# Optimization experiments

Hardware: AMD Instinct MI355X
Metric: run time of the kernel (lower is better)

Reference implementation:

```python
"""Hybrid bidirectional encoder layer (parallel head groups, Hymba-style) applied to two request groups with shared weights.

Inputs:
  x_prompt (BATCH, SEQ, D_MODEL), x_sample (DEC_BATCH, DEC_SEQ, D_MODEL)
  c_prompt (BATCH, D_MODEL), c_sample (DEC_BATCH, D_MODEL)  per-sequence conditioning vectors
  weights stacked over DEPTH layers.
Outputs: (y_prompt (BATCH, SEQ, D_MODEL), y_sample (DEC_BATCH, DEC_SEQ, D_MODEL)).

Per layer: adaLN(c) -> shift/scale/gate; h = RMSNorm_pre(x)*(1+scale)+shift; one combined input
projection split into [pool | q | k | v | gate]; branch A = multi-scale centred mean pooling minus token,
per-group linear, per-channel scale; branch B = bidirectional retention (forward + backward chunkwise
scans with separate learned multi-scale decays, rotary q/k, per-head group norm); concat * SiLU(gate);
one output projection; RMSNorm_post; x + gate * post.
"""
import jax, jax.numpy as jnp
from jax import lax
import numpy as np

D_MODEL = 1024
BATCH = 8
SEQ = 8192
DEPTH = 1
DEC_BATCH = 8
DEC_SEQ = 4096

D_MIX = 2 * D_MODEL
D_POOL = D_MIX // 2
D_RET = D_MIX - D_POOL
POOL_WINDOWS = (2, 4, 8, 16)
N_POOL_GROUPS = len(POOL_WINDOWS)
POOL_GROUP = D_POOL // N_POOL_GROUPS
N_RET_HEADS = 8
RET_HEAD_DIM = D_RET // N_RET_HEADS
CHUNK = 128
ROPE_BASE = 10000.0
NORM_EPS = 1e-6
D_IN = D_POOL + 3 * D_RET + D_MIX


def rms_norm(x, g):
    xf = x.astype(jnp.float32)
    y = xf * lax.rsqrt(jnp.mean(xf * xf, axis=-1, keepdims=True) + NORM_EPS)
    return (y * g.astype(jnp.float32)).astype(x.dtype)


def multiscale_pool(u, w_grp, scale):
    """u: (B, S, D_POOL) -> (B, S, D_POOL) float32. Centred mean over [t-w/2, t+w/2) minus token."""
    B, S, _ = u.shape
    uf = u.astype(jnp.float32).reshape(B, S, N_POOL_GROUPS, POOL_GROUP)
    cs = jnp.concatenate([jnp.zeros((B, 1, N_POOL_GROUPS, POOL_GROUP), jnp.float32),
                          jnp.cumsum(uf, axis=1)], axis=1)
    t = np.arange(S)
    outs = []
    for g, w in enumerate(POOL_WINDOWS):
        lo = np.clip(t - w // 2, 0, S)
        hi = np.clip(t + w // 2, 0, S)
        csg = cs[:, :, g]
        win_sum = jnp.take(csg, hi, axis=1) - jnp.take(csg, lo, axis=1)
        mean = win_sum / jnp.asarray(hi - lo, jnp.float32)[None, :, None]
        outs.append(mean - uf[:, :, g])
    p = jnp.stack(outs, axis=2)
    p = jnp.einsum('bsgc,gcd->bsgd', p, w_grp.astype(jnp.float32)).reshape(B, S, D_POOL)
    return p * scale.astype(jnp.float32)


def rope(x, pos):
    """x: (B, H, S, d) float32, pos: (S,) float32."""
    half = x.shape[-1] // 2
    freqs = ROPE_BASE ** (-jnp.arange(half, dtype=jnp.float32) / half)
    ang = pos[:, None] * freqs[None, :]
    cos, sin = jnp.cos(ang), jnp.sin(ang)
    x1, x2 = x[..., :half], x[..., half:]
    return jnp.concatenate([x1 * cos - x2 * sin, x2 * cos + x1 * sin], axis=-1)


def log_decay(a):
    """gamma = 1 - 2^-a per head; returns log gamma (float32)."""
    return jnp.log1p(-jnp.exp2(-a.astype(jnp.float32)))


def chunk_retention(q, k, v, log_gamma, strict):
    """Chunkwise-recurrent retention o_t = sum_{s<=t (or s<t)} gamma^{t-s} (q_t.k_s) v_s.
    q, k, v: (B, H, S, d) float32; log_gamma: (H,)."""
    B, H, S, d = q.shape
    n = S // CHUNK
    to_chunks = lambda t: jnp.moveaxis(t.reshape(B, H, n, CHUNK, d), 2, 0)
    idx = jnp.arange(CHUNK, dtype=jnp.float32)
    diff = idx[:, None] - idx[None, :]
    mask = diff > 0 if strict else diff >= 0
    lg = log_gamma[:, None, None]
    D = jnp.where(mask[None], jnp.exp(jnp.where(mask, diff, 0.0)[None] * lg), 0.0)
    q_decay = jnp.exp((idx + 1.0)[None, :] * log_gamma[:, None])[..., None]
    k_decay = jnp.exp((CHUNK - 1.0 - idx)[None, :] * log_gamma[:, None])[..., None]
    chunk_decay = jnp.exp(CHUNK * log_gamma)[:, None, None]

    def step(state, inp):
        qc, kc, vc = inp
        inner = jnp.einsum('bhid,bhjd->bhij', qc, kc) * D
        o = (jnp.einsum('bhij,bhjv->bhiv', inner, vc)
             + jnp.einsum('bhid,bhdv->bhiv', qc * q_decay, state))
        state = state * chunk_decay + jnp.einsum('bhjd,bhjv->bhdv', kc * k_decay, vc)
        return state, o

    state0 = jnp.zeros((B, H, d, d), jnp.float32)
    _, o = lax.scan(step, state0, (to_chunks(q), to_chunks(k), to_chunks(v)))
    return jnp.moveaxis(o, 0, 2).reshape(B, H, S, d)


def bidir_retention(q, k, v, dec_f, dec_b):
    """q, k, v: (B, S, D_RET) -> (B, S, D_RET) float32."""
    B, S, _ = q.shape
    heads = lambda t: t.reshape(B, S, N_RET_HEADS, RET_HEAD_DIM).transpose(0, 2, 1, 3).astype(jnp.float32)
    pos = jnp.arange(S, dtype=jnp.float32)
    qh = rope(heads(q), pos)
    kh = rope(heads(k), pos) * (RET_HEAD_DIM ** -0.5)
    vh = heads(v)
    rev = lambda t: jnp.flip(t, axis=2)
    o_f = chunk_retention(qh, kh, vh, log_decay(dec_f), strict=False)
    o_b = rev(chunk_retention(rev(qh), rev(kh), rev(vh), log_decay(dec_b), strict=True))
    o = o_f + o_b
    mu = jnp.mean(o, axis=-1, keepdims=True)
    var = jnp.mean(jnp.square(o - mu), axis=-1, keepdims=True)
    o = (o - mu) * lax.rsqrt(var + NORM_EPS)
    return o.transpose(0, 2, 1, 3).reshape(B, S, D_RET)


def encoder_layer(x, c, ada_w, ada_b, g_pre, g_post, w_in, pool_w, pool_scale, dec_f, dec_b, w_out):
    mod = jnp.einsum('bd,de->be', jax.nn.silu(c), ada_w) + ada_b
    shift, scale, gate = jnp.split(mod, 3, axis=-1)
    h = rms_norm(x, g_pre) * (1.0 + scale[:, None, :]) + shift[:, None, :]
    proj = jnp.einsum('bsd,de->bse', h, w_in)
    u_pool, q, k, v, z = jnp.split(
        proj, [D_POOL, D_POOL + D_RET, D_POOL + 2 * D_RET, D_POOL + 3 * D_RET], axis=-1)
    y_pool = multiscale_pool(u_pool, pool_w, pool_scale)
    y_ret = bidir_retention(q, k, v, dec_f, dec_b)
    y = jnp.concatenate([y_pool, y_ret], axis=-1) * jax.nn.silu(z.astype(jnp.float32))
    out = jnp.einsum('bse,ed->bsd', y.astype(x.dtype), w_out)
    return x + gate[:, None, :] * rms_norm(out, g_post)


def setup_inputs(seed: int = 0) -> dict:
    key = jax.random.key(seed)
    ks = jax.random.split(key, 16)
    f32 = jnp.float32
    nrm = lambda k, shape, s: jax.random.normal(k, shape, f32) * s
    base_decay = 5.0 + jnp.arange(N_RET_HEADS, dtype=f32)
    return {
        "x_prompt": nrm(ks[0], (BATCH, SEQ, D_MODEL), 1.0),
        "x_sample": nrm(ks[1], (DEC_BATCH, DEC_SEQ, D_MODEL), 1.0),
        "c_prompt": nrm(ks[2], (BATCH, D_MODEL), 1.0),
        "c_sample": nrm(ks[3], (DEC_BATCH, D_MODEL), 1.0),
        "ada_w": nrm(ks[4], (DEPTH, D_MODEL, 3 * D_MODEL), D_MODEL ** -0.5),
        "ada_b": nrm(ks[5], (DEPTH, 3 * D_MODEL), 0.02),
        "norm_pre": 1.0 + nrm(ks[6], (DEPTH, D_MODEL), 0.02),
        "norm_post": 1.0 + nrm(ks[7], (DEPTH, D_MODEL), 0.02),
        "w_in": nrm(ks[8], (DEPTH, D_MODEL, D_IN), D_MODEL ** -0.5),
        "pool_w": nrm(ks[9], (DEPTH, N_POOL_GROUPS, POOL_GROUP, POOL_GROUP), POOL_GROUP ** -0.5),
        "pool_scale": 1.0 + nrm(ks[10], (DEPTH, D_POOL), 0.02),
        "ret_decay_fwd": base_decay[None, :] + nrm(ks[11], (DEPTH, N_RET_HEADS), 0.1),
        "ret_decay_bwd": base_decay[None, :] + nrm(ks[12], (DEPTH, N_RET_HEADS), 0.1),
        "w_out": nrm(ks[13], (DEPTH, D_MIX, D_MODEL), D_MIX ** -0.5),
    }


def reference(x_prompt, x_sample, c_prompt, c_sample, ada_w, ada_b, norm_pre, norm_post,
              w_in, pool_w, pool_scale, ret_decay_fwd, ret_decay_bwd, w_out):
    y_prompt = x_prompt
    y_sample = x_sample
    for l in range(DEPTH):
        params = (ada_w[l], ada_b[l], norm_pre[l], norm_post[l], w_in[l], pool_w[l],
                  pool_scale[l], ret_decay_fwd[l], ret_decay_bwd[l], w_out[l])
        y_prompt = encoder_layer(y_prompt, c_prompt, *params)
        y_sample = encoder_layer(y_sample, c_sample, *params)
    return (y_prompt, y_sample)
```

## Files before the change

kernel.hip:

```cpp
#include <hip/hip_runtime.h>
#include <hip/hip_cooperative_groups.h>
#include <cstdio>
#include <cstdint>
namespace cg = cooperative_groups;

#define LAS __attribute__((address_space(3)))
typedef unsigned short bf16_t;
typedef short bf16x8 __attribute__((ext_vector_type(8)));
typedef float f32x4 __attribute__((ext_vector_type(4)));
typedef unsigned u32x4 __attribute__((ext_vector_type(4)));
typedef unsigned u32x2 __attribute__((ext_vector_type(2)));

constexpr int NTHR = 512, NWAVES = 8;
constexpr int DM = 1024, DIN = 6144, DMIX = 2048;
constexpr int T_P = 65536, T_S = 32768, T_ALL = 98304, S_P = 8192, S_S = 4096;
constexpr float EPS = 1e-6f;
constexpr size_t MiB = 1u << 20;
constexpr size_t WS_MOD = 0;
constexpr size_t WS_WIN = 1 * MiB;
constexpr size_t WS_WOUT = 13 * MiB;
constexpr size_t WS_PART = 17 * MiB;
constexpr size_t WS_H = 24 * MiB;
constexpr size_t WS_U = 216 * MiB;
constexpr size_t WS_Q = 408 * MiB;
// ... 261 lines not shown
#pragma unroll
                    for (int e = 0; e < 8; ++e) {
                        const float rev = fpos * cf[e]; const float fr_ = __builtin_amdgcn_fractf(rev);
                        const float sn = __builtin_amdgcn_sinf(fr_), cs = __builtin_amdgcn_cosf(fr_);
                        const float x1 = acc[ai][0][m][e >> 2][e & 3], x2 = acc[ai][1][m][e >> 2][e & 3];
                        o1[e] = (x1 * cs - x2 * sn) * scl; o2[e] = (x2 * cs + x1 * sn) * scl;
                    }
                    bf16_t* rp = base + (size_t)(pm * 256 + rl) * DM + head * 128 + dlo;
                    u32x4 w1, w2; w1.x = pk_bf16(o1[0], o1[1]); w1.y = pk_bf16(o1[2], o1[3]); w1.z = pk_bf16(o1[4], o1[5]); w1.w = pk_bf16(o1[6], o1[7]);
                    w2.x = pk_bf16(o2[0], o2[1]); w2.y = pk_bf16(o2[2], o2[3]); w2.z = pk_bf16(o2[4], o2[5]); w2.w = pk_bf16(o2[6], o2[7]);
                    *(u32x4*)rp = w1; *(u32x4*)(rp + 64) = w2;
                }
        } else if (pn < 16) {
            int b, t0, S; size_t gbase;
            if (pm < 256) { b = pm >> 5; t0 = (pm & 31) * 256; S = S_P; gbase = 0; } else { const int q = pm - 256; b = q >> 4; t0 = (q & 15) * 256; S = S_S; gbase = (size_t)64 * 128 * S_P; }
#pragma unroll
            for (int ai = 0; ai < 2; ++ai)
#pragma unroll
                for (int m = 0; m < 4; ++m) { const int head = 2 * (pn - 12) + ai, dv = wr * 64 + m * 16 + fr;
                    bf16_t* rp = VT + gbase + ((size_t)(b * 8 + head) * 128 + dv) * S + t0 + wc * 32 + 8 * fq;
#pragma unroll
                    for (int bj = 0; bj < 2; ++bj) { const f32x4 v0 = acc[ai][bj][m][0], v1 = acc[ai][bj][m][1];
                        u32x4 w; w.x = pk_bf16(v0[0], v0[1]); w.y = pk_bf16(v0[2], v0[3]); w.z = pk_bf16(v1[0], v1[1]); w.w = pk_bf16(v1[2], v1[3]);
                        *(u32x4*)(rp + bj * 128) = w; } }
        } else {
#pragma unroll
            for (int ai = 0; ai < 2; ++ai)
#pragma unroll
                for (int m = 0; m < 4; ++m) { bf16_t* rp = Z + (size_t)(pm * 256 + ai * 128 + wr * 64 + m * 16 + fr) * DMIX + (pn - 16) * 256 + wc * 32 + 8 * fq;
#pragma unroll
                    for (int bj = 0; bj < 2; ++bj) { const f32x4 v0 = acc[ai][bj][m][0], v1 = acc[ai][bj][m][1];
                        u32x4 w; w.x = pk_bf16(silu_f(v0[0]), silu_f(v0[1])); w.y = pk_bf16(silu_f(v0[2]), silu_f(v0[3])); w.z = pk_bf16(silu_f(v1[0]), silu_f(v1[1])); w.w = pk_bf16(silu_f(v1[2]), silu_f(v1[3]));
                        *(u32x4*)(rp + bj * 128) = w; } }
        }
    }
};

struct RItem { int S, m0, h, nsc, sc; const bf16_t* vt; };
__device__ __forceinline__ RItem ritem(const Ctx& F, int it) {
    RItem r;
    if (it < 2048) { const int bh = it >> 5; r.sc = it & 31; r.S = S_P; r.nsc = 32; r.h = bh & 7; r.m0 = (bh >> 3) * S_P + r.sc * 256; r.vt = F.VT + (size_t)bh * 128 * S_P + r.sc * 256; }
    else { const int q = it - 2048, bh = q >> 4; r.sc = q & 15; r.S = S_S; r.nsc = 16; r.h = bh & 7; r.m0 = T_P + (bh >> 3) * S_S + r.sc * 256; r.vt = F.VT + (size_t)64 * 128 * S_P + (size_t)bh * 128 * S_S + r.sc * 256; }
    return r;
}
__device__ __forceinline__ float log2_gamma(const float* dec, int h) { return log1pf(-exp2f(-dec[h])) * 1.4426950408889634f; }

__device__ __forceinline__ void ra_item(const Ctx& F, int it, LAS unsigned char* lds) {
    const RItem R = ritem(F, it);
    const int tid = F.tid, w = F.wave, lane = F.lane, l15 = lane & 15, g = lane >> 4;
    LAS unsigned char* Kl = lds;
    LAS unsigned char* Vl = lds + 69632;
#pragma unroll
    for (int p = 0; p < 8; ++p) { const int idx = p * NTHR + tid, row = idx >> 4, c = idx & 15;
        const u32x4 v = *(const u32x4*)(F.Kb + (size_t)(R.m0 + row) * DM + R.h * 128 + c * 8);
        LAS u32x2* d = (LAS u32x2*)(Kl + row * 264 + c * 16); d[0] = (u32x2){v.x, v.y}; d[1] = (u32x2){v.z, v.w}; }
#pragma unroll
    for (int p = 0; p < 8; ++p) { const int idx = p * NTHR + tid, row = idx >> 5, c = idx & 31;
        const u32x4 v = *(const u32x4*)(R.vt + (size_t)row * R.S + c * 8);
        *(LAS u32x4*)(Vl + row * 528 + c * 16) = v; }
    __syncthreads();
    const int dir = w >> 2, dk0 = (w & 3) * 32;
    const float lg2 = log2_gamma(dir ? F.dec_b : F.dec_f, R.h);
    f32x4 acc[2][8];
#pragma unroll
    for (int mt = 0; mt < 2; ++mt)
#pragma unroll
        for (int nt = 0; nt < 8; ++nt) acc[mt][nt] = (f32x4){0.f, 0.f, 0.f, 0.f};
    const LAS bf16_t* Ks = (const LAS bf16_t*)Kl;
#pragma unroll 2
    for (int kk = 0; kk < 8; ++kk) {
        float wj[8];
#pragma unroll
        for (int e = 0; e < 8; ++e) { const int j = 32 * kk + 8 * g + e; wj[e] = __builtin_amdgcn_exp2f(lg2 * (float)(dir ? j : 255 - j)); }
        bf16x8 af[2];
#pragma unroll
        for (int mt = 0; mt < 2; ++mt) { const int dk = dk0 + 16 * mt + l15; float t[8];
#pragma unroll
            for (int e = 0; e < 8; ++e) t[e] = __uint_as_float((unsigned)Ks[(32 * kk + 8 * g + e) * 132 + dk] << 16) * wj[e];
            u32x4 pa; pa.x = pk_bf16(t[0], t[1]); pa.y = pk_bf16(t[2], t[3]); pa.z = pk_bf16(t[4], t[5]); pa.w = pk_bf16(t[6], t[7]);
            af[mt] = __builtin_bit_cast(bf16x8, pa); }
#pragma unroll
        for (int nt = 0; nt < 8; ++nt) { const bf16x8 bfr = *(const LAS bf16x8*)(Vl + (16 * nt + l15) * 528 + (32 * kk + 8 * g) * 2);
#pragma unroll
            for (int mt = 0; mt < 2; ++mt) acc[mt][nt] = __builtin_amdgcn_mfma_f32_16x16x32_bf16(af[mt], bfr, acc[mt][nt], 0, 0, 0); }
    }
    bf16_t* kv = F.KV + (size_t)it * 32768 + dir * 16384;
#pragma unroll
    for (int mt = 0; mt < 2; ++mt)
#pragma unroll
        for (int nt = 0; nt < 8; ++nt) { const f32x4 v = acc[mt][nt]; u32x2 o; o.x = pk_bf16(v[0], v[1]); o.y = pk_bf16(v[2], v[3]);
            *(u32x2*)(kv + (16 * nt + l15) * 128 + dk0 + 16 * mt + 4 * g) = o; }
    __syncthreads();
}

__device__ __forceinline__ void pool_item(const Ctx& F, int pt) {
    const int cg8 = F.tid & 127, tq = F.tid >> 7, ch = 8 * cg8, half = 1 << (cg8 >> 5);
    const int m0 = pt * 64 + tq * 16; int b16, pos0; row_info(m0, b16, pos0);
    const int S = m0 < T_P ? S_P : S_S; const int mseq = m0 - pos0;
    const bf16_t* ub = F.U + (size_t)mseq * DM + ch;
    float ps[8];
    { const f32x4 a = *(const f32x4*)(F.pool_scale + ch), b = *(const f32x4*)(F.pool_scale + ch + 4); ps[0] = a.x; ps[1] = a.y; ps[2] = a.z; ps[3] = a.w; ps[4] = b.x; ps[5] = b.y; ps[6] = b.z; ps[7] = b.w; }
    float sum[8];
#pragma unroll
    for (int e = 0; e < 8; ++e) sum[e] = 0.f;
    { const int lo = max(pos0 - half, 0), hi = min(pos0 + half, S);
      for (int s = lo; s < hi; ++s) { const u32x4 v = *(const u32x4*)(ub + (size_t)s * DM);
          sum[0] += bf_lo(v.x); sum[1] += bf_hi(v.x); sum[2] += bf_lo(v.y); sum[3] += bf_hi(v.y); sum[4] += bf_lo(v.z); sum[5] += bf_hi(v.z); sum[6] += bf_lo(v.w); sum[7] += bf_hi(v.w); } }
    for (int r = 0; r < 16; ++r) {
        const int pos = pos0 + r;
        if (r > 0) {
            const int add = pos + half - 1, rem = pos - 1 - half;
            if (add < S) { const u32x4 v = *(const u32x4*)(ub + (size_t)add * DM);
                sum[0] += bf_lo(v.x); sum[1] += bf_hi(v.x); sum[2] += bf_lo(v.y); sum[3] += bf_hi(v.y); sum[4] += bf_lo(v.z); sum[5] += bf_hi(v.z); sum[6] += bf_lo(v.w); sum[7] += bf_hi(v.w); }
            if (rem >= 0) { const u32x4 v = *(const u32x4*)(ub + (size_t)rem * DM);
                sum[0] -= bf_lo(v.x); sum[1] -= bf_hi(v.x); sum[2] -= bf_lo(v.y); sum[3] -= bf_hi(v.y); sum[4] -= bf_lo(v.z); sum[5] -= bf_hi(v.z); sum[6] -= bf_lo(v.w); sum[7] -= bf_hi(v.w); }
        }
        const int lo = max(pos - half, 0), hi = min(pos + half, S); const float inv = 1.0f / (float)(hi - lo);
        const u32x4 c = *(const u32x4*)(ub + (size_t)pos * DM);
        bf16_t* zp = F.Z + (size_t)(mseq + pos) * DMIX + ch;
        const u32x4 z = *(const u32x4*)zp;
        float y[8];
        y[0] = (sum[0] * inv - bf_lo(c.x)) * ps[0] * bf_lo(z.x); y[1] = (sum[1] * inv - bf_hi(c.x)) * ps[1] * bf_hi(z.x);
        y[2] = (sum[2] * inv - bf_lo(c.y)) * ps[2] * bf_lo(z.y); y[3] = (sum[3] * inv - bf_hi(c.y)) * ps[3] * bf_hi(z.y);
        y[4] = (sum[4] * inv - bf_lo(c.z)) * ps[4] * bf_lo(z.z); y[5] = (sum[5] * inv - bf_hi(c.z)) * ps[5] * bf_hi(z.z);
        y[6] = (sum[6] * inv - bf_lo(c.w)) * ps[6] * bf_lo(z.w); y[7] = (sum[7] * inv - bf_hi(c.w)) * ps[7] * bf_hi(z.w);
        u32x4 o; o.x = pk_bf16(y[0], y[1]); o.y = pk_bf16(y[2], y[3]); o.z = pk_bf16(y[4], y[5]); o.w = pk_bf16(y[6], y[7]);
        *(u32x4*)zp = o;
    }
}

__device__ __forceinline__ void rb_scan(const Ctx& F) {
    for (int q = F.bid; q < 1024; q += F.G) {
        const int seq = q >> 3, dir = (q >> 2) & 1, quarter = q & 3;
        const int nsc = seq < 64 ? 32 : 16, it0 = seq < 64 ? seq * 32 : 2048 + (seq - 64) * 16, h = seq & 7;
        const float Gd = __builtin_amdgcn_exp2f(256.0f * log2_gamma(dir ? F.dec_b : F.dec_f, h));
        bf16_t* base = F.KV + (size_t)it0 * 32768 + dir * 16384 + quarter * 4096 + F.tid * 8;
        float st[8];
#pragma unroll
        for (int e = 0; e < 8; ++e) st[e] = 0.f;
        for (int s0 = 0; s0 < nsc; s0 += 4) {
            u32x4 v[4];
#pragma unroll
            for (int u = 0; u < 4; ++u) { const int sc = dir ? nsc - 1 - (s0 + u) : s0 + u; v[u] = *(const u32x4*)(base + (size_t)sc * 32768); }
#pragma unroll
            for (int u = 0; u < 4; ++u) { const int sc = dir ? nsc - 1 - (s0 + u) : s0 + u;
                u32x4 o; o.x = pk_bf16(st[0], st[1]); o.y = pk_bf16(st[2], st[3]); o.z = pk_bf16(st[4], st[5]); o.w = pk_bf16(st[6], st[7]);
                *(u32x4*)(base + (size_t)sc * 32768) = o;
                st[0] = st[0] * Gd + bf_lo(v[u].x); st[1] = st[1] * Gd + bf_hi(v[u].x); st[2] = st[2] * Gd + bf_lo(v[u].y); st[3] = st[3] * Gd + bf_hi(v[u].y);
                st[4] = st[4] * Gd + bf_lo(v[u].z); st[5] = st[5] * Gd + bf_hi(v[u].z); st[6] = st[6] * Gd + bf_lo(v[u].w); st[7] = st[7] * Gd + bf_hi(v[u].w); }
        }
    }
}

template <bool DUMMY>
__device__ __forceinline__ void rc_item(const Ctx& F, int it, LAS unsigned char* lds) {
    const RItem R = ritem(F, it);
    const int tid = F.tid, w = F.wave, lane = F.lane, l15 = lane & 15, g = lane >> 4;
    LAS unsigned char* Kl = lds;
    LAS unsigned char* Vl = lds + 69632;
    LAS float* tab = (LAS float*)(lds + 137216);
    const float lg2f = log2_gamma(F.dec_f, R.h), lg2b = log2_gamma(F.dec_b, R.h);
#pragma unroll
    for (int p = 0; p < 8; ++p) { const int idx = p * NTHR + tid, row = idx >> 4, c = idx & 15;
        *(LAS u32x4*)(Kl + row * 272 + c * 16) = *(const u32x4*)(F.Kb + (size_t)(R.m0 + row) * DM + R.h * 128 + c * 8); }
#pragma unroll
    for (int p = 0; p < 8; ++p) { const int idx = p * NTHR + tid, row = idx >> 5, c = idx & 31;
        *(LAS u32x4*)(Vl + row * 528 + c * 16) = *(const u32x4*)(R.vt + (size_t)row * R.S + c * 8); }
    tab[tid] = tid < 256 ? __builtin_amdgcn_exp2f(-lg2f * (float)tid) : __builtin_amdgcn_exp2f(lg2b * (float)(tid - 256));
    bf16x8 qf[2][4];
#pragma unroll
    for (int n2 = 0; n2 < 2; ++n2)
#pragma unroll
        for (int kk = 0; kk < 4; ++kk) qf[n2][kk] = *(const bf16x8*)(F.Q + (size_t)(R.m0 + 32 * w + 16 * n2 + l15) * DM + R.h * 128 + 32 * kk + 8 * g);
    __syncthreads();
    bf16x8 pf[8][2];
    {
        float fa[2], ba[2]; int irow[2];
#pragma unroll
        for (int n2 = 0; n2 < 2; ++n2) { irow[n2] = 32 * w + 16 * n2 + l15; fa[n2] = __builtin_amdgcn_exp2f(lg2f * (float)irow[n2]); ba[n2] = __builtin_amdgcn_exp2f(-lg2b * (float)irow[n2]); }
#pragma unroll
        for (int k2 = 0; k2 < 8; ++k2) {
            f32x4 s[2][2];
#pragma unroll
            for (int jj = 0; jj < 2; ++jj)
#pragma unroll
                for (int n2 = 0; n2 < 2; ++n2) s[jj][n2] = (f32x4){0.f, 0.f, 0.f, 0.f};
#pragma unroll
            for (int jj = 0; jj < 2; ++jj)
#pragma unroll
                for (int kk = 0; kk < 4; ++kk) { const bf16x8 a = *(const LAS bf16x8*)(Kl + (16 * (2 * k2 + jj) + l15) * 272 + (32 * kk + 8 * g) * 2);
#pragma unroll
                    for (int n2 = 0; n2 < 2; ++n2) s[jj][n2] = __builtin_amdgcn_mfma_f32_16x16x32_bf16(a, qf[n2][kk], s[jj][n2], 0, 0, 0); }
            f32x4 tf[2], tb[2];
#pragma unroll
            for (int jj = 0; jj < 2; ++jj) { tf[jj] = *(const LAS f32x4*)(tab + 32 * k2 + 16 * jj + 4 * g); tb[jj] = *(const LAS f32x4*)(tab + 256 + 32 * k2 + 16 * jj + 4 * g); }
#pragma unroll
            for (int n2 = 0; n2 < 2; ++n2) { float p[8];
#pragma unroll
                for (int jj = 0; jj < 2; ++jj)
#pragma unroll
                    for (int r = 0; r < 4; ++r) { const int j = 32 * k2 + 16 * jj + 4 * g + r; const float d = (j <= irow[n2]) ? fa[n2] * tf[jj][r] : ba[n2] * tb[jj][r]; p[4 * jj + r] = s[jj][n2][r] * d; }
                u32x4 pp; pp.x = pk_bf16(p[0], p[1]); pp.y = pk_bf16(p[2], p[3]); pp.z = pk_bf16(p[4], p[5]); pp.w = pk_bf16(p[6], p[7]);
                pf[k2][n2] = __builtin_bit_cast(bf16x8, pp); }
        }
    }
    f32x4 o[8][2];
#pragma unroll
    for (int mt = 0; mt < 8; ++mt)
#pragma unroll
        for (int n2 = 0; n2 < 2; ++n2) o[mt][n2] = (f32x4){0.f, 0.f, 0.f, 0.f};
#pragma unroll
    for (int mt = 0; mt < 8; ++mt)
#pragma unroll
        for (int k2 = 0; k2 < 8; ++k2) { const LAS unsigned char* vp = Vl + (16 * mt + l15) * 528 + (32 * k2 + 4 * g) * 2;
            const u32x2 lo = *(const LAS u32x2*)vp, hi = *(const LAS u32x2*)(vp + 32);
            const bf16x8 a = __builtin_bit_cast(bf16x8, (u32x4){lo.x, lo.y, hi.x, hi.y});
#pragma unroll
            for (int n2 = 0; n2 < 2; ++n2) o[mt][n2] = __builtin_amdgcn_mfma_f32_16x16x32_bf16(a, pf[k2][n2], o[mt][n2], 0, 0, 0); }
    __syncthreads();
    { const bf16_t* kv = F.KV + (size_t)it * 32768;
#pragma unroll
      for (int p = 0; p < 8; ++p) { const int idx = p * NTHR + tid, row = idx >> 4, c = idx & 15;
          *(LAS u32x4*)(Kl + row * 272 + c * 16) = *(const u32x4*)(kv + (size_t)idx * 8); } }
    __syncthreads();
    {
        float qfd[2], qbd[2];
#pragma unroll
        for (int n2 = 0; n2 < 2; ++n2) { const int i = 32 * w + 16 * n2 + l15; qfd[n2] = __builtin_amdgcn_exp2f(lg2f * (float)(i + 1)); qbd[n2] = __builtin_amdgcn_exp2f(lg2b * (float)(256 - i)); }
#pragma unroll
        for (int mt = 0; mt < 8; ++mt) {
            f32x4 tf[2], tb[2];
#pragma unroll
            for (int n2 = 0; n2 < 2; ++n2) { tf[n2] = (f32x4){0.f, 0.f, 0.f, 0.f}; tb[n2] = (f32x4){0.f, 0.f, 0.f, 0.f}; }
#pragma unroll
            for (int kk = 0; kk < 4; ++kk) { const LAS unsigned char* sp = Kl + (16 * mt + l15) * 272 + (32 * kk + 8 * g) * 2;
                const bf16x8 af = *(const LAS bf16x8*)sp, ab = *(const LAS bf16x8*)(sp + 34816);
#pragma unroll
                for (int n2 = 0; n2 < 2; ++n2) { tf[n2] = __builtin_amdgcn_mfma_f32_16x16x32_bf16(af, qf[n2][kk], tf[n2], 0, 0, 0); tb[n2] = __builtin_amdgcn_mfma_f32_16x16x32_bf16(ab, qf[n2][kk], tb[n2], 0, 0, 0); } }
#pragma unroll
            for (int n2 = 0; n2 < 2; ++n2) o[mt][n2] += tf[n2] * qfd[n2] + tb[n2] * qbd[n2];
        }
    }
#pragma unroll
    for (int n2 = 0; n2 < 2; ++n2) {
        float s1 = 0.f;
#pragma unroll
        for (int mt = 0; mt < 8; ++mt) s1 += (o[mt][n2][0] + o[mt][n2][1]) + (o[mt][n2][2] + o[mt][n2][3]);
        s1 += __shfl_xor(s1, 16); s1 += __shfl_xor(s1, 32);
        const float mu = s1 * (1.0f / 128.0f); float s2 = 0.f;
#pragma unroll
        for (int mt = 0; mt < 8; ++mt) { const f32x4 d = o[mt][n2] - mu; s2 += (d[0] * d[0] + d[1] * d[1]) + (d[2] * d[2] + d[3] * d[3]); }
        s2 += __shfl_xor(s2, 16); s2 += __shfl_xor(s2, 32);
        const float rs = rsqrtf(s2 * (1.0f / 128.0f) + EPS);
        bf16_t* zp = F.Z + (size_t)(R.m0 + 32 * w + 16 * n2 + l15) * DMIX + 1024 + R.h * 128 + 4 * g;
#pragma unroll
        for (int mt = 0; mt < 8; ++mt) { const u32x2 z = *(const u32x2*)(zp + 16 * mt); const f32x4 d = (o[mt][n2] - mu) * rs;
            u32x2 ov; ov.x = pk_bf16(d[0] * bf_lo(z.x), d[1] * bf_hi(z.x)); ov.y = pk_bf16(d[2] * bf_lo(z.y), d[3] * bf_hi(z.y));
            if (DUMMY) *(u32x2*)(F.U + (size_t)(R.m0 + 32 * w + 16 * n2 + l15) * DM + R.h * 128 + 4 * g + 16 * mt) = ov; else *(u32x2*)(zp + 16 * mt) = ov; }
    }
    __syncthreads();
}

struct SchedOut {
    const char* Y; const char* W; int G, c;
    __device__ __forceinline__ bool next(int i, pg8::Unit& u) const {
        int pm, pn; if (!pg8::order_next(i, G, c, T_ALL / 256, DM / 256, pm, pn)) return false;
        const size_t tstep = (size_t)256 * DMIX * 2; u.a = Y + (size_t)pm * tstep; u.b = W + (size_t)pn * tstep; u.pm = pm; u.pn = pn; return true;
    }
};
struct EpiOut {
    bf16_t* O; float* part;
    __device__ __forceinline__ void operator()(const f32x4 (&acc)[2][2][4][2], const pg8::Unit& u, int wr, int wc, int fr, int fq) const {
#pragma unroll
        for (int ai = 0; ai < 2; ++ai)
#pragma unroll
            for (int m = 0; m < 4; ++m) { const size_t row = (size_t)(u.pm * 256 + ai * 128 + wr * 64 + m * 16 + fr); bf16_t* rp = O + row * DM + u.pn * 256 + wc * 32 + 8 * fq; float ss = 0.f;
#pragma unroll
                for (int bj = 0; bj < 2; ++bj) { const f32x4 v0 = acc[ai][bj][m][0], v1 = acc[ai][bj][m][1];
                    ss += (v0[0] * v0[0] + v0[1] * v0[1]) + (v0[2] * v0[2] + v0[3] * v0[3]) + (v1[0] * v1[0] + v1[1] * v1[1]) + (v1[2] * v1[2] + v1[3] * v1[3]);
                    u32x4 w; w.x = pk_bf16(v0[0], v0[1]); w.y = pk_bf16(v0[2], v0[3]); w.z = pk_bf16(v1[0], v1[1]); w.w = pk_bf16(v1[2], v1[3]);
                    *(u32x4*)(rp + bj * 128) = w; }
                ss += __shfl_xor(ss, 16); ss += __shfl_xor(ss, 32);
                if (fq == 0) part[row * 16 + u.pn * 4 + wc] = ss; }
    }
};

__device__ __forceinline__ void p7_final(const Ctx& F) {
    const int gw = F.bid * NWAVES + F.wave, NGW = F.G * NWAVES;
    for (int gi = gw; gi < T_ALL / 16; gi += NGW) {
        const int m0 = gi * 16; int b16, pos; row_info(m0, b16, pos);
        const float* md = F.mod + b16 * 3072 + 2048;
        f32x4 gg[4];
#pragma unroll
        for (int j = 0; j < 4; ++j) { const int c = 4 * F.lane + 256 * j; gg[j] = *(const f32x4*)(F.g_post + c) * *(const f32x4*)(md + c); }
        for (int r = 0; r < 16; ++r) {
            const int m = m0 + r;
            float ss = F.part[(size_t)m * 16 + (F.lane & 15)];
            ss += __shfl_xor(ss, 1); ss += __shfl_xor(ss, 2); ss += __shfl_xor(ss, 4); ss += __shfl_xor(ss, 8);
            const float rstd = rsqrtf(ss * (1.f / DM) + EPS);
            const f32x4* xr = (const f32x4*)x_row(F, m) + F.lane;
            const u32x2* orow = (const u32x2*)(F.OUTB + (size_t)m * DM) + F.lane;
            f32x4* dst = (f32x4*)(F.out + (size_t)m * DM) + F.lane;
#pragma unroll
            for (int j = 0; j < 4; ++j) { const u32x2 ov = orow[64 * j]; const f32x4 xv = xr[64 * j];
                f32x4 y; y.x = xv.x + gg[j].x * (bf_lo(ov.x) * rstd); y.y = xv.y + gg[j].y * (bf_hi(ov.x) * rstd); y.z = xv.z + gg[j].z * (bf_lo(ov.y) * rstd); y.w = xv.w + gg[j].w * (bf_hi(ov.y) * rstd);
                dst[64 * j] = y; }
        }
    }
}

__global__ void __launch_bounds__(NTHR, 2) fwd_megakernel(Args args) {
    extern __shared__ __attribute__((aligned(16))) unsigned char smem[];
    cg::grid_group grid = cg::this_grid();
    LAS unsigned char* lds = (LAS unsigned char*)smem;
    Ctx F;
    F.xp = args.in[0]; F.xs = args.in[1]; F.cp = args.in[2]; F.cs = args.in[3]; F.ada_w = args.in[4]; F.ada_b = args.in[5]; F.g_pre = args.in[6]; F.g_post = args.in[7];
    F.w_in = args.in[8]; F.pool_w = args.in[9]; F.pool_scale = args.in[10]; F.dec_f = args.in[11]; F.dec_b = args.in[12]; F.w_out = args.in[13];
    F.out = args.out; F.ws = args.ws;
    F.mod = (float*)(args.ws + WS_MOD); F.WinT = (bf16_t*)(args.ws + WS_WIN); F.WoutT = (bf16_t*)(args.ws + WS_WOUT); F.part = (float*)(args.ws + WS_PART);
    F.H = (bf16_t*)(args.ws + WS_H); F.U = (bf16_t*)(args.ws + WS_U); F.Q = (bf16_t*)(args.ws + WS_Q); F.Kb = (bf16_t*)(args.ws + WS_K); F.VT = (bf16_t*)(args.ws + WS_VT);
    F.Z = (bf16_t*)args.out; F.KV = (bf16_t*)(args.ws + WS_H); F.OUTB = (bf16_t*)(args.ws + WS_U);
    F.tid = threadIdx.x; F.lane = F.tid & 63; F.wave = __builtin_amdgcn_readfirstlane(F.tid >> 6); F.G = gridDim.x; F.bid = blockIdx.x;
    const int lo = args.ph_lo, hi = args.ph_hi;
#define IN(k) (lo <= (k) && (k) < hi)
#define SEAM(k) do { if (IN(k) && IN((k) + 1)) grid.sync(); } while (0)
    if (IN(0)) { p0_prologue(F, lds); } SEAM(0);
    if (IN(1)) { p1_prenorm(F); } SEAM(1);
#ifndef PROBE_DUP
#define PROBE_DUP 0
#endif
    if (IN(2)) { for (int rep = 0; rep < (PROBE_DUP == 2 ? 2 : 1); ++rep) { SchedIn S{(const char*)F.H, (const char*)F.WinT, F.G, F.bid}; EpiIn E{F.U, F.Q, F.Kb, F.VT, F.Z}; pg8::gemm_phase<EpiIn, SchedIn>(lds, DM, S, E); } } SEAM(2);
    if (IN(3)) {
        if (F.bid & 1) for (int pt = F.bid; pt < T_ALL / 64; pt += F.G) pool_item(F, pt);
        for (int rep = 0; rep < (PROBE_DUP == 3 ? 2 : 1); ++rep) for (int it = F.bid; it < 3072; it += F.G) ra_item(F, it, lds);
        if (!(F.bid & 1)) for (int pt = F.bid; pt < T_ALL / 64; pt += F.G) pool_item(F, pt);
    } SEAM(3);
    if (IN(4)) { rb_scan(F); } SEAM(4);
    if (IN(5)) { if (PROBE_DUP == 5) for (int it = F.bid; it < 3072; it += F.G) rc_item<true>(F, it, lds);
                 for (int it = F.bid; it < 3072; it += F.G) rc_item<false>(F, it, lds); } SEAM(5);
    if (IN(6)) { for (int rep = 0; rep < (PROBE_DUP == 6 ? 2 : 1); ++rep) { SchedOut S{(const char*)F.Z, (const char*)F.WoutT, F.G, F.bid}; EpiOut E{F.OUTB, F.part}; pg8::gemm_phase<EpiOut, SchedOut>(lds, DMIX, S, E); } } SEAM(6);
    if (IN(7)) { p7_final(F); }
}

#ifndef N_LAUNCH_MODE
#define N_LAUNCH_MODE 1
#endif

extern "C" void kernel_launch(void* const* d_in, const int* in_sizes, int n_in, void* d_out, int out_size, void* d_ws, size_t ws_size, hipStream_t stream) {
    static int grid = 0;
    if (grid == 0) {
        if (n_in != 14 || out_size != T_ALL * DM || ws_size < WS_END) { fprintf(stderr, "kernel_launch: unexpected shapes (n_in %d out %d ws %zu)\n", n_in, out_size, ws_size); grid = -1; return; }
        int dev = 0, cus = 0, per_cu = 0;
        hipGetDevice(&dev); hipDeviceGetAttribute(&cus, hipDeviceAttributeMultiprocessorCount, dev);
        if (hipFuncSetAttribute((const void*)fwd_megakernel, hipFuncAttributeMaxDynamicSharedMemorySize, LDS_BYTES) != hipSuccess) { fprintf(stderr, "kernel_launch: hipFuncSetAttribute failed\n"); grid = -1; return; }
        if (hipOccupancyMaxActiveBlocksPerMultiprocessor(&per_cu, (const void*)fwd_megakernel, NTHR, LDS_BYTES) != hipSuccess || per_cu < 1) { fprintf(stderr, "kernel_launch: occupancy query says %d\n", per_cu); per_cu = 1; }
        (void)hipGetLastError();
        grid = cus * per_cu;
        fprintf(stderr, "kernel_launch: cus %d per_cu %d grid %d\n", cus, per_cu, grid);
    }
    if (grid < 0) return;
    Args a{};
    for (int i = 0; i < 14; ++i) a.in[i] = (const float*)d_in[i];
    a.out = (float*)d_out; a.ws = (unsigned char*)d_ws;
#if N_LAUNCH_MODE == 1
    a.ph_lo = 0; a.ph_hi = 8;
    void* kargs[] = {&a};
    hipError_t e = hipLaunchCooperativeKernel((const void*)fwd_megakernel, dim3(grid), dim3(NTHR), kargs, LDS_BYTES, stream);
    if (e != hipSuccess) fprintf(stderr, "kernel_launch: cooperative launch failed: %s (grid %d)\n", hipGetErrorString(e), grid);
#else
    for (int p = 0; p < 8; ++p) { a.ph_lo = p; a.ph_hi = p + 1; hipLaunchKernelGGL(fwd_megakernel, dim3(grid), dim3(NTHR), LDS_BYTES, stream, a); }
#endif
}
```

Before: 2.905 ms.

## Pipeline retention chunk phase with async global-to-LDS loads and swizzled double buffers

Rewrites the intra-chunk retention phase as a persistent loop that prefetches K/V halves and the carried KV state straight into LDS with global_load_lds, double-buffering across half-chunks and items. The padded LDS layouts become XOR-swizzled 256-byte rows to avoid bank conflicts, and the score/PV work is split into two 128-column halves so each half overlaps with the next load. Q for the next item is loaded early. This hides global-load latency behind MFMA work, at the cost of more barriers and more complex buffer reuse logic; it also adds extra probe duplication hooks.

New measurement: 2.751 ms. 1.06x faster.

```diff
diff --git a/kernel.hip b/kernel.hip
--- a/kernel.hip
+++ b/kernel.hip
@@ -437,113 +437,149 @@
     }
 }
 
-template <bool DUMMY>
-__device__ __forceinline__ void rc_item(const Ctx& F, int it, LAS unsigned char* lds) {
-    const RItem R = ritem(F, it);
-    const int tid = F.tid, w = F.wave, lane = F.lane, l15 = lane & 15, g = lane >> 4;
-    LAS unsigned char* Kl = lds;
-    LAS unsigned char* Vl = lds + 69632;
-    LAS float* tab = (LAS float*)(lds + 137216);
-    const float lg2f = log2_gamma(F.dec_f, R.h), lg2b = log2_gamma(F.dec_b, R.h);
-#pragma unroll
-    for (int p = 0; p < 8; ++p) { const int idx = p * NTHR + tid, row = idx >> 4, c = idx & 15;
-        *(LAS u32x4*)(Kl + row * 272 + c * 16) = *(const u32x4*)(F.Kb + (size_t)(R.m0 + row) * DM + R.h * 128 + c * 8); }
-#pragma unroll
-    for (int p = 0; p < 8; ++p) { const int idx = p * NTHR + tid, row = idx >> 5, c = idx & 31;
-        *(LAS u32x4*)(Vl + row * 528 + c * 16) = *(const u32x4*)(R.vt + (size_t)row * R.S + c * 8); }
-    tab[tid] = tid < 256 ? __builtin_amdgcn_exp2f(-lg2f * (float)tid) : __builtin_amdgcn_exp2f(lg2b * (float)(tid - 256));
+__device__ __forceinline__ unsigned rc_voff(int lane, int v, unsigned pitch) { const int rsub = lane >> 4, cpos = lane & 15; return (unsigned)rsub * pitch + (unsigned)((cpos ^ (4 * v + rsub)) << 4); }
+__device__ __forceinline__ void rc_issue_A(const Ctx& F, const RItem& R, int h2, LAS unsigned char* buf, int w, int lane) {
+    const bool isk = w < 4; const unsigned pitch = isk ? 2048u : 2u * (unsigned)R.S;
+    const char* ub = isk ? (const char*)(F.Kb + (size_t)(R.m0 + 128 * h2) * DM + R.h * 128) : (const char*)(R.vt + 128 * h2);
+    LAS unsigned char* lb = buf + (isk ? 0 : 32768) + (w & 3) * 8192;
+    unsigned vo[4];
+#pragma unroll
+    for (int v = 0; v < 4; ++v) vo[v] = rc_voff(lane, v, pitch);
+#pragma unroll
+    for (int i = 0; i < 8; ++i) {
+        const int qq = 8 * (w & 3) + i;
+        __builtin_amdgcn_global_load_lds((const unsigned*)(ub + (size_t)(4 * qq) * pitch + vo[i & 3]), (LAS unsigned*)(lb + i * 1024), 16, 0, 0);
+    }
+}
+__device__ __forceinline__ void rc_issue_B(const Ctx& F, int it, LAS unsigned char* buf, int w, int lane) {
+    const char* ub = (const char*)(F.KV + (size_t)it * 32768) + w * 8192;
+    LAS unsigned char* lb = buf + w * 8192;
+    unsigned vo[4];
+#pragma unroll
+    for (int v = 0; v < 4; ++v) vo[v] = rc_voff(lane, v, 256u);
+#pragma unroll
+    for (int i = 0; i < 8; ++i)
+        __builtin_amdgcn_global_load_lds((const unsigned*)(ub + i * 1024 + vo[i & 3]), (LAS unsigned*)(lb + i * 1024), 16, 0, 0);
+}
+__device__ __forceinline__ void rc_load_q(const Ctx& F, const RItem& R, int w, int l15, int g, bf16x8 (&qf)[2][4]) {
+#pragma unroll
+    for (int n2 = 0; n2 < 2; ++n2)
+#pragma unroll
+        for (int kk = 0; kk < 4; ++kk) qf[n2][kk] = *(const bf16x8*)(F.Q + (size_t)(R.m0 + 32 * w + 16 * n2 + l15) * DM + R.h * 128 + 32 * kk + 8 * g);
+}
+__device__ __forceinline__ void rc_half(const LAS unsigned char* buf, const LAS float* tab, int h2, const bf16x8 (&qf)[2][4], f32x4 (&o)[8][2],
+                                        const float (&fa)[2], const float (&ba)[2], const int (&irow)[2], int l15, int g) {
+#pragma unroll 1
+    for (int k2 = 0; k2 < 4; ++k2) {
+        f32x4 s[2][2];
+#pragma unroll
+        for (int jj = 0; jj < 2; ++jj)
+#pragma unroll
+            for (int n2 = 0; n2 < 2; ++n2) s[jj][n2] = (f32x4){0.f, 0.f, 0.f, 0.f};
+#pragma unroll
+        for (int jj = 0; jj < 2; ++jj)
+#pragma unroll
+            for (int kk = 0; kk < 4; ++kk) { const bf16x8 a = *(const LAS bf16x8*)(buf + (16 * (2 * k2 + jj) + l15) * 256 + (((4 * kk + g) ^ l15) << 4));
+#pragma unroll
+                for (int n2 = 0; n2 < 2; ++n2) s[jj][n2] = __builtin_amdgcn_mfma_f32_16x16x32_bf16(a, qf[n2][kk], s[jj][n2], 0, 0, 0); }
+        const int jb = 128 * h2 + 32 * k2 + 4 * g;
+        f32x4 tf[2], tb[2];
+#pragma unroll
+        for (int jj = 0; jj < 2; ++jj) { tf[jj] = *(const LAS f32x4*)(tab + jb + 16 * jj); tb[jj] = *(const LAS f32x4*)(tab + 256 + jb + 16 * jj); }
+        bf16x8 pf[2];
+#pragma unroll
+        for (int n2 = 0; n2 < 2; ++n2) { float p[8];
+#pragma unroll
+            for (int jj = 0; jj < 2; ++jj)
+#pragma unroll
+                for (int r = 0; r < 4; ++r) { const int j = jb + 16 * jj + r; const float d = (j <= irow[n2]) ? fa[n2] * tf[jj][r] : ba[n2] * tb[jj][r]; p[4 * jj + r] = s[jj][n2][r] * d; }
+            u32x4 pp; pp.x = pk_bf16(p[0], p[1]); pp.y = pk_bf16(p[2], p[3]); pp.z = pk_bf16(p[4], p[5]); pp.w = pk_bf16(p[6], p[7]);
+            pf[n2] = __builtin_bit_cast(bf16x8, pp); }
+#pragma unroll
+        for (int mt = 0; mt < 8; ++mt) { const LAS unsigned char* vp = buf + 32768 + (16 * mt + l15) * 256 + 8 * (g & 1); const int c0 = 4 * k2 + (g >> 1);
+            const u32x2 lo = *(const LAS u32x2*)(vp + ((c0 ^ l15) << 4)), hi = *(const LAS u32x2*)(vp + (((c0 + 2) ^ l15) << 4));
+            const bf16x8 a = __builtin_bit_cast(bf16x8, (u32x4){lo.x, lo.y, hi.x, hi.y});
+#pragma unroll
+            for (int n2 = 0; n2 < 2; ++n2) o[mt][n2] = __builtin_amdgcn_mfma_f32_16x16x32_bf16(a, pf[n2], o[mt][n2], 0, 0, 0);
+            if (mt & 1) __builtin_amdgcn_sched_barrier(0); }
+    }
+}
+#define RC_WAIT_BAR() do { asm volatile("s_waitcnt vmcnt(0)" ::: "memory"); __syncthreads(); } while (0)
+__device__ __forceinline__ void rc_phase(const Ctx& F, LAS unsigned char* lds) {
+    const int tid = F.tid, w = F.wave;
+    const int nitems = (3072 - F.bid + F.G - 1) / F.G;
+    if (nitems <= 0) return;
+    LAS float* tabs = (LAS float*)(lds + 131072);
+    RItem R = ritem(F, F.bid);
     bf16x8 qf[2][4];
-#pragma unroll
-    for (int n2 = 0; n2 < 2; ++n2)
-#pragma unroll
-        for (int kk = 0; kk < 4; ++kk) qf[n2][kk] = *(const bf16x8*)(F.Q + (size_t)(R.m0 + 32 * w + 16 * n2 + l15) * DM + R.h * 128 + 32 * kk + 8 * g);
-    __syncthreads();
-    bf16x8 pf[8][2];
-    {
+    rc_issue_A(F, R, 0, lds, w, F.lane);
+    rc_load_q(F, R, w, F.lane & 15, F.lane >> 4, qf);
+    for (int n = 0; n < nitems; ++n) {
+        int lane_o = F.lane; asm volatile("" : "+v"(lane_o));
+        const int lane = lane_o, l15 = lane & 15, g = lane >> 4;
+        const int it = F.bid + n * F.G, par = n & 1;
+        LAS unsigned char* b0 = lds + par * 65536; LAS unsigned char* b1 = lds + (par ^ 1) * 65536;
+        LAS float* tab = tabs + par * 512;
+        const float lg2f = log2_gamma(F.dec_f, R.h), lg2b = log2_gamma(F.dec_b, R.h);
+        tab[tid] = tid < 256 ? __builtin_amdgcn_exp2f(-lg2f * (float)tid) : __builtin_amdgcn_exp2f(lg2b * (float)(tid - 256));
         float fa[2], ba[2]; int irow[2];
 #pragma unroll
         for (int n2 = 0; n2 < 2; ++n2) { irow[n2] = 32 * w + 16 * n2 + l15; fa[n2] = __builtin_amdgcn_exp2f(lg2f * (float)irow[n2]); ba[n2] = __builtin_amdgcn_exp2f(-lg2b * (float)irow[n2]); }
-#pragma unroll
-        for (int k2 = 0; k2 < 8; ++k2) {
-            f32x4 s[2][2];
-#pragma unroll
-            for (int jj = 0; jj < 2; ++jj)
-#pragma unroll
-                for (int n2 = 0; n2 < 2; ++n2) s[jj][n2] = (f32x4){0.f, 0.f, 0.f, 0.f};
-#pragma unroll
-            for (int jj = 0; jj < 2; ++jj)
-#pragma unroll
-                for (int kk = 0; kk < 4; ++kk) { const bf16x8 a = *(const LAS bf16x8*)(Kl + (16 * (2 * k2 + jj) + l15) * 272 + (32 * kk + 8 * g) * 2);
-#pragma unroll
-                    for (int n2 = 0; n2 < 2; ++n2) s[jj][n2] = __builtin_amdgcn_mfma_f32_16x16x32_bf16(a, qf[n2][kk], s[jj][n2], 0, 0, 0); }
-            f32x4 tf[2], tb[2];
-#pragma unroll
-            for (int jj = 0; jj < 2; ++jj) { tf[jj] = *(const LAS f32x4*)(tab + 32 * k2 + 16 * jj + 4 * g); tb[jj] = *(const LAS f32x4*)(tab + 256 + 32 * k2 + 16 * jj + 4 * g); }
-#pragma unroll
-            for (int n2 = 0; n2 < 2; ++n2) { float p[8];
-#pragma unroll
-                for (int jj = 0; jj < 2; ++jj)
-#pragma unroll
-                    for (int r = 0; r < 4; ++r) { const int j = 32 * k2 + 16 * jj + 4 * g + r; const float d = (j <= irow[n2]) ? fa[n2] * tf[jj][r] : ba[n2] * tb[jj][r]; p[4 * jj + r] = s[jj][n2][r] * d; }
-                u32x4 pp; pp.x = pk_bf16(p[0], p[1]); pp.y = pk_bf16(p[2], p[3]); pp.z = pk_bf16(p[4], p[5]); pp.w = pk_bf16(p[6], p[7]);
-                pf[k2][n2] = __builtin_bit_cast(bf16x8, pp); }
-        }
-    }
-    f32x4 o[8][2];
-#pragma unroll
-    for (int mt = 0; mt < 8; ++mt)
-#pragma unroll
-        for (int n2 = 0; n2 < 2; ++n2) o[mt][n2] = (f32x4){0.f, 0.f, 0.f, 0.f};
-#pragma unroll
-    for (int mt = 0; mt < 8; ++mt)
-#pragma unroll
-        for (int k2 = 0; k2 < 8; ++k2) { const LAS unsigned char* vp = Vl + (16 * mt + l15) * 528 + (32 * k2 + 4 * g) * 2;
-            const u32x2 lo = *(const LAS u32x2*)vp, hi = *(const LAS u32x2*)(vp + 32);
-            const bf16x8 a = __builtin_bit_cast(bf16x8, (u32x4){lo.x, lo.y, hi.x, hi.y});
-#pragma unroll
-            for (int n2 = 0; n2 < 2; ++n2) o[mt][n2] = __builtin_amdgcn_mfma_f32_16x16x32_bf16(a, pf[k2][n2], o[mt][n2], 0, 0, 0); }
-    __syncthreads();
-    { const bf16_t* kv = F.KV + (size_t)it * 32768;
-#pragma unroll
-      for (int p = 0; p < 8; ++p) { const int idx = p * NTHR + tid, row = idx >> 4, c = idx & 15;
-          *(LAS u32x4*)(Kl + row * 272 + c * 16) = *(const u32x4*)(kv + (size_t)idx * 8); } }
-    __syncthreads();
-    {
-        float qfd[2], qbd[2];
-#pragma unroll
-        for (int n2 = 0; n2 < 2; ++n2) { const int i = 32 * w + 16 * n2 + l15; qfd[n2] = __builtin_amdgcn_exp2f(lg2f * (float)(i + 1)); qbd[n2] = __builtin_amdgcn_exp2f(lg2b * (float)(256 - i)); }
-#pragma unroll
-        for (int mt = 0; mt < 8; ++mt) {
-            f32x4 tf[2], tb[2];
-#pragma unroll
-            for (int n2 = 0; n2 < 2; ++n2) { tf[n2] = (f32x4){0.f, 0.f, 0.f, 0.f}; tb[n2] = (f32x4){0.f, 0.f, 0.f, 0.f}; }
-#pragma unroll
-            for (int kk = 0; kk < 4; ++kk) { const LAS unsigned char* sp = Kl + (16 * mt + l15) * 272 + (32 * kk + 8 * g) * 2;
-                const bf16x8 af = *(const LAS bf16x8*)sp, ab = *(const LAS bf16x8*)(sp + 34816);
-#pragma unroll
-                for (int n2 = 0; n2 < 2; ++n2) { tf[n2] = __builtin_amdgcn_mfma_f32_16x16x32_bf16(af, qf[n2][kk], tf[n2], 0, 0, 0); tb[n2] = __builtin_amdgcn_mfma_f32_16x16x32_bf16(ab, qf[n2][kk], tb[n2], 0, 0, 0); } }
-#pragma unroll
-            for (int n2 = 0; n2 < 2; ++n2) o[mt][n2] += tf[n2] * qfd[n2] + tb[n2] * qbd[n2];
-        }
-    }
-#pragma unroll
-    for (int n2 = 0; n2 < 2; ++n2) {
-        float s1 = 0.f;
-#pragma unroll
-        for (int mt = 0; mt < 8; ++mt) s1 += (o[mt][n2][0] + o[mt][n2][1]) + (o[mt][n2][2] + o[mt][n2][3]);
-        s1 += __shfl_xor(s1, 16); s1 += __shfl_xor(s1, 32);
-        const float mu = s1 * (1.0f / 128.0f); float s2 = 0.f;
-#pragma unroll
-        for (int mt = 0; mt < 8; ++mt) { const f32x4 d = o[mt][n2] - mu; s2 += (d[0] * d[0] + d[1] * d[1]) + (d[2] * d[2] + d[3] * d[3]); }
-        s2 += __shfl_xor(s2, 16); s2 += __shfl_xor(s2, 32);
-        const float rs = rsqrtf(s2 * (1.0f / 128.0f) + EPS);
-        bf16_t* zp = F.Z + (size_t)(R.m0 + 32 * w + 16 * n2 + l15) * DMIX + 1024 + R.h * 128 + 4 * g;
-#pragma unroll
-        for (int mt = 0; mt < 8; ++mt) { const u32x2 z = *(const u32x2*)(zp + 16 * mt); const f32x4 d = (o[mt][n2] - mu) * rs;
-            u32x2 ov; ov.x = pk_bf16(d[0] * bf_lo(z.x), d[1] * bf_hi(z.x)); ov.y = pk_bf16(d[2] * bf_lo(z.y), d[3] * bf_hi(z.y));
-            if (DUMMY) *(u32x2*)(F.U + (size_t)(R.m0 + 32 * w + 16 * n2 + l15) * DM + R.h * 128 + 4 * g + 16 * mt) = ov; else *(u32x2*)(zp + 16 * mt) = ov; }
-    }
-    __syncthreads();
+        f32x4 o[8][2];
+#pragma unroll
+        for (int mt = 0; mt < 8; ++mt)
+#pragma unroll
+            for (int n2 = 0; n2 < 2; ++n2) o[mt][n2] = (f32x4){0.f, 0.f, 0.f, 0.f};
+        RC_WAIT_BAR();
+        rc_issue_A(F, R, 1, b1, w, lane);
+        rc_half(b0, tab, 0, qf, o, fa, ba, irow, l15, g);
+        RC_WAIT_BAR();
+        rc_issue_B(F, it, b0, w, lane);
+        rc_half(b1, tab, 1, qf, o, fa, ba, irow, l15, g);
+        RC_WAIT_BAR();
+        const bool more = (n + 1 < nitems);
+        RItem Rn = R;
+        if (more) { Rn = ritem(F, it + F.G); rc_issue_A(F, Rn, 0, b1, w, lane); }
+        {
+            float qfd[2], qbd[2];
+#pragma unroll
+            for (int n2 = 0; n2 < 2; ++n2) { qfd[n2] = __builtin_amdgcn_exp2f(lg2f * (float)(irow[n2] + 1)); qbd[n2] = __builtin_amdgcn_exp2f(lg2b * (float)(256 - irow[n2])); }
+#pragma unroll
+            for (int mt = 0; mt < 8; ++mt) {
+                f32x4 tf[2], tb[2];
+#pragma unroll
+                for (int n2 = 0; n2 < 2; ++n2) { tf[n2] = (f32x4){0.f, 0.f, 0.f, 0.f}; tb[n2] = (f32x4){0.f, 0.f, 0.f, 0.f}; }
+#pragma unroll
+                for (int kk = 0; kk < 4; ++kk) { const LAS unsigned char* sp = b0 + (16 * mt + l15) * 256 + (((4 * kk + g) ^ l15) << 4);
+                    const bf16x8 af = *(const LAS bf16x8*)sp, ab = *(const LAS bf16x8*)(sp + 32768);
+#pragma unroll
+                    for (int n2 = 0; n2 < 2; ++n2) { tf[n2] = __builtin_amdgcn_mfma_f32_16x16x32_bf16(af, qf[n2][kk], tf[n2], 0, 0, 0); tb[n2] = __builtin_amdgcn_mfma_f32_16x16x32_bf16(ab, qf[n2][kk], tb[n2], 0, 0, 0); } }
+#pragma unroll
+                for (int n2 = 0; n2 < 2; ++n2) o[mt][n2] += tf[n2] * qfd[n2] + tb[n2] * qbd[n2];
+                __builtin_amdgcn_sched_barrier(0);
+            }
+        }
+        bf16_t* zbase = F.Z + (size_t)(R.m0 + 32 * w + l15) * DMIX + 1024 + R.h * 128 + 4 * g;
+        if (more) { R = Rn; rc_load_q(F, R, w, l15, g, qf); }
+#pragma unroll
+        for (int n2 = 0; n2 < 2; ++n2) {
+            float s1 = 0.f;
+#pragma unroll
+            for (int mt = 0; mt < 8; ++mt) s1 += (o[mt][n2][0] + o[mt][n2][1]) + (o[mt][n2][2] + o[mt][n2][3]);
+            s1 += __shfl_xor(s1, 16); s1 += __shfl_xor(s1, 32);
+            const float mu = s1 * (1.0f / 128.0f); float s2 = 0.f;
+#pragma unroll
+            for (int mt = 0; mt < 8; ++mt) { const f32x4 d = o[mt][n2] - mu; s2 += (d[0] * d[0] + d[1] * d[1]) + (d[2] * d[2] + d[3] * d[3]); }
+            s2 += __shfl_xor(s2, 16); s2 += __shfl_xor(s2, 32);
+            const float rs = rsqrtf(s2 * (1.0f / 128.0f) + EPS);
+            bf16_t* zp = zbase + (size_t)(16 * n2) * DMIX;
+#pragma unroll
+            for (int mt = 0; mt < 8; ++mt) { const u32x2 z = *(const u32x2*)(zp + 16 * mt); const f32x4 d = (o[mt][n2] - mu) * rs;
+                u32x2 ov; ov.x = pk_bf16(d[0] * bf_lo(z.x), d[1] * bf_hi(z.x)); ov.y = pk_bf16(d[2] * bf_lo(z.y), d[3] * bf_hi(z.y));
+                *(u32x2*)(zp + 16 * mt) = ov; }
+        }
+    }
+    RC_WAIT_BAR();
 }
 
 struct SchedOut {
@@ -594,6 +630,9 @@
     }
 }
 
+#ifndef PROBE_DUP
+#define PROBE_DUP 0
+#endif
 __global__ void __launch_bounds__(NTHR, 2) fwd_megakernel(Args args) {
     extern __shared__ __attribute__((aligned(16))) unsigned char smem[];
     cg::grid_group grid = cg::this_grid();
@@ -609,11 +648,8 @@
     const int lo = args.ph_lo, hi = args.ph_hi;
 #define IN(k) (lo <= (k) && (k) < hi)
 #define SEAM(k) do { if (IN(k) && IN((k) + 1)) grid.sync(); } while (0)
-    if (IN(0)) { p0_prologue(F, lds); } SEAM(0);
-    if (IN(1)) { p1_prenorm(F); } SEAM(1);
-#ifndef PROBE_DUP
-#define PROBE_DUP 0
-#endif
+    if (IN(0)) { p0_prologue(F, lds); if (PROBE_DUP == 10) { __syncthreads(); p0_prologue(F, lds); } } SEAM(0);
+    if (IN(1)) { p1_prenorm(F); if (PROBE_DUP == 11) p1_prenorm(F); } SEAM(1);
     if (IN(2)) { for (int rep = 0; rep < (PROBE_DUP == 2 ? 2 : 1); ++rep) { SchedIn S{(const char*)F.H, (const char*)F.WinT, F.G, F.bid}; EpiIn E{F.U, F.Q, F.Kb, F.VT, F.Z}; pg8::gemm_phase<EpiIn, SchedIn>(lds, DM, S, E); } } SEAM(2);
     if (IN(3)) {
         if (F.bid & 1) for (int pt = F.bid; pt < T_ALL / 64; pt += F.G) pool_item(F, pt);
@@ -621,10 +657,9 @@
         if (!(F.bid & 1)) for (int pt = F.bid; pt < T_ALL / 64; pt += F.G) pool_item(F, pt);
     } SEAM(3);
     if (IN(4)) { rb_scan(F); } SEAM(4);
-    if (IN(5)) { if (PROBE_DUP == 5) for (int it = F.bid; it < 3072; it += F.G) rc_item<true>(F, it, lds);
-                 for (int it = F.bid; it < 3072; it += F.G) rc_item<false>(F, it, lds); } SEAM(5);
+    if (IN(5)) { rc_phase(F, lds); } SEAM(5);
     if (IN(6)) { for (int rep = 0; rep < (PROBE_DUP == 6 ? 2 : 1); ++rep) { SchedOut S{(const char*)F.Z, (const char*)F.WoutT, F.G, F.bid}; EpiOut E{F.OUTB, F.part}; pg8::gemm_phase<EpiOut, SchedOut>(lds, DMIX, S, E); } } SEAM(6);
-    if (IN(7)) { p7_final(F); }
+    if (IN(7)) { p7_final(F); if (PROBE_DUP == 17) p7_final(F); }
 }
 
 #ifndef N_LAUNCH_MODE
```
